# Kernel tuning notes

Hardware: AMD Instinct MI355X
Metric: run time of the kernel (lower is better)

## Reference

```python
"""Hybrid bidirectional encoder trunk: 2 layers of macaron-SwiGLU + parallel head groups
(LongNet-style dilated sliding-window attention  ||  windowed GQA with per-head sink),
T5 relative-position bias shared by all layers, RMSNorm pre-norm, final RMSNorm.

Inputs:  x_prompt (BATCH, SEQ, D_MODEL), x_sample (DEC_BATCH, DEC_SEQ, D_MODEL), weights.
Outputs: (y_prompt (BATCH, SEQ, D_MODEL), y_sample (DEC_BATCH, DEC_SEQ, D_MODEL)).
"""
import jax, jax.numpy as jnp
from jax import lax
import numpy as np

D_MODEL = 1024
BATCH = 16
SEQ = 4096
DEPTH = 2
DEC_BATCH = 4
DEC_SEQ = 4096

HEAD_DIM = 64
N_HEADS_A = 8
N_HEADS_B = 8
N_KV_B = 2
MIX_WIDTH = (N_HEADS_A + N_HEADS_B) * HEAD_DIM
DILATED_PAIRS = ((128, 1), (512, 4), (2048, 16))
WINDOW_B = 128
D_FF = 2816
N_BUCKETS = 32
MAX_DISTANCE = 1024
EPS = 1e-6
NEG_INF = -1e30
IN_WIDTHS = (N_HEADS_A * HEAD_DIM, N_HEADS_A * HEAD_DIM, N_HEADS_A * HEAD_DIM,
             N_HEADS_B * HEAD_DIM, N_KV_B * HEAD_DIM, N_KV_B * HEAD_DIM)
W_IN_COLS = sum(IN_WIDTHS)


def rms_norm(x, g):
    x32 = x.astype(jnp.float32)
    y = x32 * lax.rsqrt(jnp.mean(x32 * x32, axis=-1, keepdims=True) + EPS)
    return (y * g.astype(jnp.float32)).astype(x.dtype)


def swiglu(x, w_gate, w_up, w_down):
    return (jax.nn.silu(x @ w_gate) * (x @ w_up)) @ w_down


def _rel_bucket(rel):
    nb = N_BUCKETS // 2
    max_exact = nb // 2
    n = np.abs(rel)
    large = max_exact + (np.log(np.maximum(n, 1).astype(np.float32) / max_exact)
                         / np.log(MAX_DISTANCE / max_exact) * (nb - max_exact)).astype(np.int32)
    large = np.minimum(large, nb - 1)
    return ((rel > 0).astype(np.int32) * nb + np.where(n < max_exact, n, large)).astype(np.int32)


def _band_bias(rel_table, head_lo, n_heads, win, dilation):
    qq = np.arange(win)[:, None]
    kk = np.arange(3 * win)[None, :]
    bucket = jnp.asarray(_rel_bucket((kk - win - qq) * dilation))
    b = rel_table[:, head_lo:head_lo + n_heads][bucket]
    return jnp.transpose(b, (2, 0, 1))


def band_attention(q, k, v, bias, win, sink=None):
    """Bidirectional banded attention |i-j| <= win, computed in blocks of win queries
    against the 3*win keys of the neighbouring blocks.
    q: (B, L, Hq, dh); k, v: (B, L, Hk, dh); bias: (Hq, win, 3win); sink: (Hq,) or None.
    Returns o (B, L, Hq, dh) and log-sum-exp (B, L, Hq) in float32."""
    B, L, Hq, dh = q.shape
    Hk = k.shape[2]
    G = Hq // Hk
    nblk = -(-L // win)
    Lp = nblk * win
    qp = jnp.pad(q, ((0, 0), (0, Lp - L), (0, 0), (0, 0))).reshape(B, nblk, win, Hk, G, dh)
    pad_kv = ((0, 0), (win, Lp - L + win), (0, 0), (0, 0))

    def blocks3(t):
        t = jnp.pad(t, pad_kv).reshape(B, nblk + 2, win, Hk, dh)
        return jnp.concatenate([t[:, :-2], t[:, 1:-1], t[:, 2:]], axis=2)

    kb, vb = blocks3(k), blocks3(v)
    s = jnp.einsum('bnqhgd,bnkhd->bnhgqk', qp, kb, preferred_element_type=jnp.float32) * (dh ** -0.5)
    s = s + bias.reshape(Hk, G, win, 3 * win).astype(jnp.float32)
    qq = np.arange(win)[:, None]
    kk = np.arange(3 * win)[None, :]
    band = np.abs(kk - win - qq) <= win
    kpos = np.arange(nblk)[:, None] * win + kk - win
    inside = (kpos >= 0) & (kpos < L)
    mask = jnp.asarray(band[None, :, :] & inside[:, None, :])
    s = jnp.where(mask[None, :, None, None], s, NEG_INF)
    m = jnp.max(s, axis=-1)
    if sink is not None:
        sink_l = sink.astype(jnp.float32).reshape(Hk, G, 1)
        m = jnp.maximum(m, sink_l)
    p = jnp.exp(s - m[..., None])
    denom = jnp.sum(p, axis=-1)
    if sink is not None:
        denom = denom + jnp.exp(sink_l - m)
    o = jnp.einsum('bnhgqk,bnkhd->bnqhgd', (p / denom[..., None]).astype(v.dtype), vb)
    o = o.reshape(B, Lp, Hq, dh)[:, :L]
    lse = jnp.transpose(m + jnp.log(denom), (0, 1, 4, 2, 3)).reshape(B, Lp, Hq)[:, :L]
    return o, lse


def dilated_attention(q, k, v, rel_table):
    """LongNet mixture of dilations, bidirectional: for each (window, dilation) pair every
    query attends to positions i + d*t, |d*t| <= window/2, keys gathered by stride
    (residue classes mod d); branch outputs combined with weights proportional to their
    softmax denominators. q, k, v: (B, S, H, dh)."""
    B, S, H, dh = q.shape
    outs, lses = [], []
    for window, d in DILATED_PAIRS:
        win = window // (2 * d)

        def to_sub(t):
            return jnp.transpose(t.reshape(B, S // d, d, H, dh), (0, 2, 1, 3, 4)).reshape(B * d, S // d, H, dh)

        bias = _band_bias(rel_table, 0, H, win, d)
        o, lse = band_attention(to_sub(q), to_sub(k), to_sub(v), bias, win)
        outs.append(jnp.transpose(o.reshape(B, d, S // d, H, dh), (0, 2, 1, 3, 4)).reshape(B, S, H, dh))
        lses.append(jnp.transpose(lse.reshape(B, d, S // d, H), (0, 2, 1, 3)).reshape(B, S, H))
    w = jax.nn.softmax(jnp.stack(lses, axis=0), axis=0)
    return jnp.einsum('ibsh,ibshd->bshd', w.astype(q.dtype), jnp.stack(outs, axis=0))


def encoder_layer(x, rel_table, ffn1_norm, ffn1_w_gate, ffn1_w_up, ffn1_w_down,
                  attn_norm, w_in, w_out, sink,
                  ffn2_norm, ffn2_w_gate, ffn2_w_up, ffn2_w_down):
    B, S, _ = x.shape
    x = x + 0.5 * swiglu(rms_norm(x, ffn1_norm), ffn1_w_gate, ffn1_w_up, ffn1_w_down)
    h = rms_norm(x, attn_norm)
    proj = h @ w_in
    offsets = np.cumsum(IN_WIDTHS)[:-1].tolist()
    qa, ka, va, qb, kb, vb = jnp.split(proj, offsets, axis=-1)
    qa = qa.reshape(B, S, N_HEADS_A, HEAD_DIM)
    ka = ka.reshape(B, S, N_HEADS_A, HEAD_DIM)
    va = va.reshape(B, S, N_HEADS_A, HEAD_DIM)
    qb = qb.reshape(B, S, N_HEADS_B, HEAD_DIM)
    kb = kb.reshape(B, S, N_KV_B, HEAD_DIM)
    vb = vb.reshape(B, S, N_KV_B, HEAD_DIM)
    oa = dilated_attention(qa, ka, va, rel_table)
    bias_b = _band_bias(rel_table, N_HEADS_A, N_HEADS_B, WINDOW_B, 1)
    ob, _ = band_attention(qb, kb, vb, bias_b, WINDOW_B, sink)
    o = jnp.concatenate([oa.reshape(B, S, -1), ob.reshape(B, S, -1)], axis=-1)
    x = x + o @ w_out
    x = x + 0.5 * swiglu(rms_norm(x, ffn2_norm), ffn2_w_gate, ffn2_w_up, ffn2_w_down)
    return x


def trunk(x, rel_table, ffn1_norm, ffn1_w_gate, ffn1_w_up, ffn1_w_down,
          attn_norm, w_in, w_out, sink,
          ffn2_norm, ffn2_w_gate, ffn2_w_up, ffn2_w_down, final_norm):
    for l in range(DEPTH):
        x = encoder_layer(x, rel_table, ffn1_norm[l], ffn1_w_gate[l], ffn1_w_up[l], ffn1_w_down[l],
                          attn_norm[l], w_in[l], w_out[l], sink[l],
                          ffn2_norm[l], ffn2_w_gate[l], ffn2_w_up[l], ffn2_w_down[l])
    return rms_norm(x, final_norm)


def setup_inputs(seed: int = 0) -> dict:
    key = jax.random.key(seed)
    ks = jax.random.split(key, 17)
    f32 = jnp.float32
    nrm = lambda k, shape, scale: jax.random.normal(k, shape, f32) * scale
    gain = lambda k, shape: 1.0 + 0.02 * jax.random.normal(k, shape, f32)
    return {
        'x_prompt': jax.random.normal(ks[0], (BATCH, SEQ, D_MODEL), f32),
        'x_sample': jax.random.normal(ks[1], (DEC_BATCH, DEC_SEQ, D_MODEL), f32),
        'rel_table': nrm(ks[2], (N_BUCKETS, N_HEADS_A + N_HEADS_B), 0.5),
        'ffn1_norm': gain(ks[3], (DEPTH, D_MODEL)),
        'ffn1_w_gate': nrm(ks[4], (DEPTH, D_MODEL, D_FF), D_MODEL ** -0.5),
        'ffn1_w_up': nrm(ks[5], (DEPTH, D_MODEL, D_FF), D_MODEL ** -0.5),
        'ffn1_w_down': nrm(ks[6], (DEPTH, D_FF, D_MODEL), D_FF ** -0.5),
        'attn_norm': gain(ks[7], (DEPTH, D_MODEL)),
        'w_in': nrm(ks[8], (DEPTH, D_MODEL, W_IN_COLS), D_MODEL ** -0.5),
        'w_out': nrm(ks[9], (DEPTH, MIX_WIDTH, D_MODEL), MIX_WIDTH ** -0.5),
        'sink': nrm(ks[10], (DEPTH, N_HEADS_B), 0.5),
        'ffn2_norm': gain(ks[11], (DEPTH, D_MODEL)),
        'ffn2_w_gate': nrm(ks[12], (DEPTH, D_MODEL, D_FF), D_MODEL ** -0.5),
        'ffn2_w_up': nrm(ks[13], (DEPTH, D_MODEL, D_FF), D_MODEL ** -0.5),
        'ffn2_w_down': nrm(ks[14], (DEPTH, D_FF, D_MODEL), D_FF ** -0.5),
        'final_norm': gain(ks[15], (D_MODEL,)),
    }


def reference(x_prompt, x_sample, rel_table, ffn1_norm, ffn1_w_gate, ffn1_w_up, ffn1_w_down,
              attn_norm, w_in, w_out, sink,
              ffn2_norm, ffn2_w_gate, ffn2_w_up, ffn2_w_down, final_norm):
    y_prompt = trunk(x_prompt, rel_table, ffn1_norm, ffn1_w_gate, ffn1_w_up, ffn1_w_down,
                     attn_norm, w_in, w_out, sink,
                     ffn2_norm, ffn2_w_gate, ffn2_w_up, ffn2_w_down, final_norm)
    y_sample = trunk(x_sample, rel_table, ffn1_norm, ffn1_w_gate, ffn1_w_up, ffn1_w_down,
                     attn_norm, w_in, w_out, sink,
                     ffn2_norm, ffn2_w_gate, ffn2_w_up, ffn2_w_down, final_norm)
    return (y_prompt, y_sample)
```

## Files before the change

### kernel.hip

```cpp
#include <hip/hip_runtime.h>
#include <hip/hip_cooperative_groups.h>
#include <cstdio>
#include <cstdint>
namespace cg = cooperative_groups;

#ifndef MK_PER_PHASE
#define MK_PER_PHASE 0
#endif

#define LAS __attribute__((address_space(3)))
typedef unsigned short bf16_t;
typedef short bf16x8 __attribute__((ext_vector_type(8)));
typedef float f32x4 __attribute__((ext_vector_type(4)));
typedef float f32x16 __attribute__((ext_vector_type(16)));
typedef unsigned u32x4 __attribute__((ext_vector_type(4)));
typedef unsigned u32x2 __attribute__((ext_vector_type(2)));
typedef short s16x4 __attribute__((ext_vector_type(4)));

constexpr int T = 81920, TP = 65536, DM = 1024, FF = 2816, NQKV = 2304, SEQ = 4096, NSEQ = 20;
constexpr float EPS = 1e-6f, LOG2E = 1.4426950408889634f;
constexpr float QSCALE = 0.125f * LOG2E;

constexpr size_t MiB = 1u << 20;
constexpr size_t WS_SS = 1 * MiB;
// ... 45 lines not shown
#pragma unroll
                for (int n = 0; n < 2; ++n)
#pragma unroll
                    for (int j = 0; j < 4; ++j) {
                        const float g = acc[ai][0][m][n][j] * rs, up = acc[ai][1][m][n][j] * rs;
                        const float e = __builtin_amdgcn_exp2f(-g * LOG2E);
                        hv[n * 4 + j] = g * __builtin_amdgcn_rcpf(1.0f + e) * up;
                    }
                u32x4 w; w.x = cvt_pk_bf16(hv[0], hv[1]); w.y = cvt_pk_bf16(hv[2], hv[3]); w.z = cvt_pk_bf16(hv[4], hv[5]); w.w = cvt_pk_bf16(hv[6], hv[7]);
                *(u32x4*)(H + (size_t)row * FF + col0) = w;
            }
    }
};
struct EpiQKV {
    static constexpr bool PERM = true;
    bf16_t* P; const float* ss;
    __device__ __forceinline__ void operator()(const f32x4 (&acc)[2][2][4][2], const Unit& u, int wr, int wc, int fr, int fq) const {
        const int row0 = u.pm * BM + wr * 64 + fr; const int col0 = u.pn * BM + wc * 32 + 8 * fq;
        const float cs = (u.pn < 2 || u.pn == 6 || u.pn == 7) ? QSCALE : 1.0f;
#pragma unroll
        for (int ai = 0; ai < 2; ++ai)
#pragma unroll
            for (int m = 0; m < 4; ++m) {
                const int row = row0 + ai * HALF + m * 16;
                const float rs = __builtin_amdgcn_rsqf(ss[row] * (1.0f / 1024.0f) + EPS) * cs;
#pragma unroll
                for (int bj = 0; bj < 2; ++bj) {
                    const f32x4 v0 = acc[ai][bj][m][0] * rs, v1 = acc[ai][bj][m][1] * rs;
                    u32x4 w; w.x = cvt_pk_bf16(v0[0], v0[1]); w.y = cvt_pk_bf16(v0[2], v0[3]); w.z = cvt_pk_bf16(v1[0], v1[1]); w.w = cvt_pk_bf16(v1[2], v1[3]);
                    *(u32x4*)(P + (size_t)row * NQKV + col0 + bj * HALF) = w;
                }
            }
    }
};
struct EpiRes {
    static constexpr bool PERM = true;
    const float* srcA; const float* srcB; float* out; bf16_t* xb; float* ssn; float alpha;
    __device__ __forceinline__ void operator()(const f32x4 (&acc)[2][2][4][2], const Unit& u, int wr, int wc, int fr, int fq) const {
        const int row0 = u.pm * BM + wr * 64 + fr; const int col0 = u.pn * BM + wc * 32 + 8 * fq;
#pragma unroll
        for (int ai = 0; ai < 2; ++ai)
#pragma unroll
            for (int m = 0; m < 4; ++m) {
                const int row = row0 + ai * HALF + m * 16;
                const float* src = (row >= TP) ? srcB + (size_t)(row - TP) * DM : srcA + (size_t)row * DM;
                const size_t off = (size_t)row * DM + col0;
                float s = 0.f;
#pragma unroll
                for (int bj = 0; bj < 2; ++bj) {
                    f32x4 a = *(const f32x4*)(src + col0 + bj * HALF), b = *(const f32x4*)(src + col0 + bj * HALF + 4);
                    a = a + acc[ai][bj][m][0] * alpha; b = b + acc[ai][bj][m][1] * alpha;
                    *(f32x4*)(out + off + bj * HALF) = a; *(f32x4*)(out + off + bj * HALF + 4) = b;
                    u32x4 w; w.x = cvt_pk_bf16(a[0], a[1]); w.y = cvt_pk_bf16(a[2], a[3]); w.z = cvt_pk_bf16(b[0], b[1]); w.w = cvt_pk_bf16(b[2], b[3]);
                    *(u32x4*)(xb + off + bj * HALF) = w;
                    s += (a[0] * a[0] + a[1] * a[1]) + (a[2] * a[2] + a[3] * a[3]) + (b[0] * b[0] + b[1] * b[1]) + (b[2] * b[2] + b[3] * b[3]);
                }
                s += __shfl_xor(s, 16); s += __shfl_xor(s, 32);
                if (fq == 0) atomicAdd(ssn + row, s);
                asm volatile("" ::: "memory");
            }
    }
};

template <class Epi, class Sched>
__device__ __forceinline__ void gemm_phase(LAS unsigned char* lds, const int tid, const Gemm g, const Sched& S, const Epi& E) {
    const int wid = __builtin_amdgcn_readfirstlane(tid >> 6), lane = tid & 63, wr = wid >> 2, wc = wid & 3, fr = lane & 15, fq = lane >> 4;
    const int K = g.K, nt = K / BK;
    unsigned voffA[2], voffB[2];
#pragma unroll
    for (int i = 0; i < 2; ++i) { int R, C; stage_rc(tid * 16 + i * 8192, R, C); const int Rb = Epi::PERM ? ((R & ~31) + perm32(R & 31)) : R;
        voffA[i] = (unsigned)(R * K + C) * 2u; voffB[i] = (unsigned)(Rb * K + C) * 2u; }
    const size_t kstep = (size_t)(BK * 2);
    const size_t hstep = (size_t)HALF * K * 2;
    const size_t tstep = 2 * hstep;
    const unsigned ldsw = (unsigned)wid * 1024u;
    const int aoff = lds_byte(wr * 64 + fr, fq * 8), boff = lds_byte(wc * 32 + fr, fq * 8);
#define PG8_SA(b, h) (((b) * 2 + (h)) * HTB)
#define PG8_SB(b, h) ((4 + (b) * 2 + (h)) * HTB)
#define PG8_STAGE(bufoff, gbase, voff) do { _Pragma("unroll") for (int _i = 0; _i < 2; ++_i) \
        __builtin_amdgcn_global_load_lds((const unsigned*)((const char*)(gbase) + (voff)[_i]), (LAS unsigned*)(lds + (bufoff) + ldsw + _i * 8192), 16, 0, 0); } while (0)
#define PG8_LDA(dst, b, h) do { _Pragma("unroll") for (int m = 0; m < 4; ++m) _Pragma("unroll") for (int k = 0; k < 2; ++k) dst[m][k] = *(const LAS bf16x8*)(lds + PG8_SA(b, h) + aoff + m * 2048 + k * 1024); } while (0)
#define PG8_LDB(dst, b, h) do { _Pragma("unroll") for (int n = 0; n < 2; ++n) _Pragma("unroll") for (int k = 0; k < 2; ++k) dst[n][k] = *(const LAS bf16x8*)(lds + PG8_SB(b, h) + boff + n * 2048 + k * 1024); } while (0)
#define PG8_MMA(ai, bj, At, Bt) do { __builtin_amdgcn_s_setprio(1); _Pragma("unroll") for (int m = 0; m < 4; ++m) _Pragma("unroll") for (int n = 0; n < 2; ++n) _Pragma("unroll") for (int k = 0; k < 2; ++k) \
        acc[ai][bj][m][n] = __builtin_amdgcn_mfma_f32_16x16x32_bf16(Bt[n][k], At[m][k], acc[ai][bj][m][n], 0, 0, 0); __builtin_amdgcn_s_setprio(0); } while (0)
#define PG8_WAIT_V(n) asm volatile("s_waitcnt vmcnt(" #n ")" ::: "memory")
#define PG8_WAIT_L(n) asm volatile("s_waitcnt lgkmcnt(" #n ")" ::: "memory")
#define PG8_BAR __builtin_amdgcn_s_barrier()
#define PG8_SCHED __builtin_amdgcn_sched_barrier(0)
    Unit cur, nxt; int ui = 0;
    if (!S.next(0, cur)) return;
    f32x4 acc[2][2][4][2];
#pragma unroll
    for (int a = 0; a < 2; ++a)
#pragma unroll
        for (int b = 0; b < 2; ++b)
#pragma unroll
            for (int m = 0; m < 4; ++m)
#pragma unroll
                for (int n = 0; n < 2; ++n) acc[a][b][m][n] = (f32x4){0.f, 0.f, 0.f, 0.f};
    bf16x8 At[4][2], B0[2][2], B1[2][2];
    const char* cA = (const char*)g.A + (size_t)cur.pm * tstep; const char* cB = (const char*)g.Bt + (size_t)cur.pn * tstep;
    PG8_STAGE(PG8_SB(0, 0), cB, voffB); PG8_STAGE(PG8_SB(0, 1), cB + hstep, voffB); PG8_STAGE(PG8_SA(0, 0), cA, voffA); PG8_STAGE(PG8_SA(0, 1), cA + hstep, voffA);
    if (wr == 1) PG8_BAR;
    PG8_WAIT_V(2); PG8_BAR;
    PG8_STAGE(PG8_SB(1, 0), cB + kstep, voffB); PG8_STAGE(PG8_SA(1, 0), cA + kstep, voffA); PG8_STAGE(PG8_SB(1, 1), cB + hstep + kstep, voffB);
    PG8_WAIT_V(6); PG8_BAR;
    for (;;) {
// ... 87 lines not shown
    if (threadIdx.x == 0) {
        unsigned* bar = b.bar;
        __builtin_amdgcn_s_waitcnt(0);
        unsigned nloc = b.st[0], nx = b.st[1];
        if (nloc == 0u) { xcd_barrier_complete(bar, b.x, nloc, nx); b.st[0] = nloc; b.st[1] = nx; }
        const unsigned old = xb_add(&bar[XB_XSUB(b.x)], 1u);
        const unsigned gen = old / nloc;
        if (old + 1u == (gen + 1u) * nloc) {
            __builtin_amdgcn_fence(__ATOMIC_RELEASE, "agent");
            asm volatile("s_waitcnt vmcnt(0)" ::: "memory");
            const unsigned og = xb_add(&bar[XB_TOP], 1u);
            const unsigned tg = og / nx;
            if (og + 1u == (tg + 1u) * nx) xb_add(&bar[XB_TOPGEN], 1u);
            else XB_SPIN(xb_ld(&bar[XB_TOPGEN]) == tg, bar);
            __builtin_amdgcn_fence(__ATOMIC_ACQUIRE, "agent");
            xb_add(&bar[XB_XGEN(b.x)], 1u);
            asm volatile("s_waitcnt vmcnt(0)" ::: "memory");
        } else {
            XB_SPIN(xb_ld(&bar[XB_XGEN(b.x)]) == gen, bar);
            __builtin_amdgcn_fence(__ATOMIC_ACQUIRE, "agent");
            asm volatile("s_waitcnt vmcnt(0)" ::: "memory");
        }
    }
    __syncthreads();
}


__device__ __forceinline__ float wave_sum(float v) {
#pragma unroll
    for (int o = 1; o < 64; o <<= 1) v += __shfl_xor(v, o);
    return v;
}
__device__ __forceinline__ unsigned pk2(float lo, float hi) { return pg8::cvt_pk_bf16(lo, hi); }
__device__ __forceinline__ int rel_bucket(int rel) {
    const int n = rel < 0 ? -rel : rel;
    const int v = n < 8 ? n : 8 + (n >= 15) + (n >= 27) + (n >= 50) + (n >= 91) + (n >= 166) + (n >= 305) + (n >= 559);
    return (rel > 0 ? 16 : 0) + v;
}

__device__ __forceinline__ void transpose_item(const float* W, int K, int N, const float* gain, bf16_t* WT, int mode, LAS float* scr, int item, int lane) {
    const int nblk = N / 32, kb = item / nblk, nb = item % nblk, k0 = 64 * kb, n0 = 32 * nb;
#pragma unroll 8
    for (int i = 0; i < 32; ++i) { const int kk = 2 * i + (lane >> 5); float w = W[(size_t)(k0 + kk) * N + n0 + (lane & 31)]; if (gain) w *= gain[k0 + kk]; scr[kk * 33 + (lane & 31)] = w; }
    asm volatile("s_waitcnt lgkmcnt(0)" ::: "memory");
    const int c = lane & 7;
    const int d0 = (mode == 0) ? n0 : ((n0 >> 7) * 256 + (n0 & 127) + (mode == 2 ? 128 : 0));
#pragma unroll
    for (int j = 0; j < 4; ++j) { const int n = (lane >> 3) + 8 * j; const LAS float* s = scr + (8 * c) * 33 + n;
        u32x4 o; o.x = pk2(s[0 * 33], s[1 * 33]); o.y = pk2(s[2 * 33], s[3 * 33]); o.z = pk2(s[4 * 33], s[5 * 33]); o.w = pk2(s[6 * 33], s[7 * 33]);
        *(u32x4*)(WT + (size_t)(d0 + n) * K + k0 + 8 * c) = o; }
    asm volatile("s_waitcnt lgkmcnt(0)" ::: "memory");
}

constexpr int ATT_TB_OFF = 73728, ATT_TB_N = 384;
constexpr int ATT_V_OFF = 36864;
template <bool DIL>
__device__ __forceinline__ void attn_unit(LAS unsigned char* lds, const int tid, const bf16_t* proj, const float* rel, const float* sink, bf16_t* obuf, unsigned char* ws, int u) {
    constexpr int PPK = DIL ? 32 : 8;
    constexpr int NIT = DIL ? 4 : 1;
    constexpr int KS = DIL ? 528 : 144;
    constexpr int VS = DIL ? 576 : 192;
    constexpr int WIN = DIL ? 64 : 128;
    constexpr int KFIRST = -WIN;
    constexpr int NCH = DIL ? 3 : 5;
    const int lane = tid & 63, wid = __builtin_amdgcn_readfirstlane(tid >> 6);
    const int hl = wid >> 1, qh = wid & 1, r = lane & 31, h = lane >> 5;
    int b, br = 0, sh = 0, rho = 0, q0, Ls, qcol, kcol, vcol, bhead, ocol; bf16_t* op; long ostride;
    if (DIL) {
        const int hg = u & 1, blk = (u >> 1) & 63, rest = u >> 7; br = rest % 3; b = rest / 3; sh = 2 * br;
        const int nb = 64 >> sh; rho = blk >> (6 - sh); q0 = 64 * (blk & (nb - 1)); Ls = SEQ >> sh;
        qcol = hg * 256; kcol = 512 + hg * 256; vcol = 1024 + hg * 256; bhead = hg * 4; ocol = hg * 256;
        op = (br == 2) ? (bf16_t*)(ws + WS_OP2) : (bf16_t*)(ws + WS_XB + (size_t)br * OP_BYTES); ostride = 512;
    } else {
        const int kvh = u & 1, tile = (u >> 1) & 63; b = u >> 7; q0 = 64 * tile; Ls = SEQ;
        qcol = 1536 + kvh * 256; kcol = 2048 + kvh * 64; vcol = 2176 + kvh * 64; bhead = 8 + kvh * 4; ocol = 512 + kvh * 256;
        op = obuf; ostride = 1024;
    }
    const int d = 1 << sh;
    const size_t tok0 = (size_t)b * SEQ + rho;
    const size_t tstride = (size_t)d * NQKV;
    LAS float* tb = (LAS float*)(lds + ATT_TB_OFF);
    __syncthreads();
    for (int e = tid; e < 4 * ATT_TB_N; e += 512) {
        const int hh = e / ATT_TB_N, idx = e % ATT_TB_N, delta = idx - 191;
        float v = -1e30f;
        if (delta >= -WIN && delta <= WIN) v = rel[rel_bucket(delta * d) * 16 + bhead + hh] * LOG2E;
        tb[e] = v;
    }
    bf16x8 qf[4];
    {
        const bf16_t* qrow = proj + (tok0 + (size_t)(q0 + 32 * qh + r) * d) * NQKV + qcol + hl * 64 + 8 * h;
#pragma unroll
        for (int s = 0; s < 4; ++s) qf[s] = *(const bf16x8*)(qrow + 16 * s);
    }
    int c_lo = 0, c_hi = NCH - 1;
    while (q0 + KFIRST + 64 * c_lo < 0) ++c_lo;
    while (q0 + KFIRST + 64 * c_hi >= Ls) --c_hi;
    u32x4 kreg[NIT], vreg[NIT];
    const bf16_t* kbase = proj + tok0 * NQKV;
#define ATT_PREFETCH(c) do { const int ks0 = q0 + KFIRST + 64 * (c); _Pragma("unroll") for (int i = 0; i < NIT; ++i) { const int p = tid + 512 * i, key = p / PPK, hc = p % PPK; \
        const bf16_t* src = kbase + (size_t)(ks0 + key) * tstride + hc * 8; kreg[i] = *(const u32x4*)(src + kcol); vreg[i] = *(const u32x4*)(src + vcol); } } while (0)
    ATT_PREFETCH(c_lo);
    float m_run, l_run;
    if (DIL) { m_run = -1e30f; l_run = 0.f; } else { m_run = sink[(bhead - 8) + hl] * LOG2E; l_run = (h == 0) ? 1.0f : 0.0f; }
    f32x16 o0, o1;
#pragma unroll
    for (int i = 0; i < 16; ++i) { o0[i] = 0.f; o1[i] = 0.f; }
    const int hlk = DIL ? hl : 0;
    const LAS unsigned char* kread = lds + r * KS + hlk * 128 + 16 * h;
    const LAS unsigned char* vread = lds + ATT_V_OFF + (4 * h + ((lane & 15) >> 2)) * VS + (hlk * 64 + 16 * ((lane >> 4) & 1) + 4 * (lane & 3)) * 2;
    for (int c = c_lo; c <= c_hi; ++c) {
        __syncthreads();
#pragma unroll
        for (int i = 0; i < NIT; ++i) { const int p = tid + 512 * i, key = p / PPK, hc = p % PPK;
            *(LAS u32x4*)(lds + key * KS + hc * 16) = kreg[i]; *(LAS u32x4*)(lds + ATT_V_OFF + key * VS + hc * 16) = vreg[i]; }
        __syncthreads();
        if (c < c_hi) ATT_PREFETCH(c + 1);
        f32x16 x0, x1;
#pragma unroll
        for (int i = 0; i < 16; ++i) { x0[i] = 0.f; x1[i] = 0.f; }
#pragma unroll
        for (int s = 0; s < 4; ++s) {
            const bf16x8 a0 = *(const LAS bf16x8*)(kread + s * 32), a1 = *(const LAS bf16x8*)(kread + 32 * KS + s * 32);
            x0 = __builtin_amdgcn_mfma_f32_32x32x16_bf16(a0, qf[s], x0, 0, 0, 0);
            x1 = __builtin_amdgcn_mfma_f32_32x32x16_bf16(a1, qf[s], x1, 0, 0, 0);
        }
        const LAS float* tbp = tb + hl * ATT_TB_N + (KFIRST + 64 * c + 191 + 4 * h - 32 * qh - r);
        float mx = -1e30f;
#pragma unroll
        for (int i = 0; i < 16; ++i) { const int ko = (i & 3) + 8 * (i >> 2); x0[i] += tbp[ko]; x1[i] += tbp[32 + ko]; mx = fmaxf(mx, fmaxf(x0[i], x1[i])); }
        mx = fmaxf(mx, __shfl_xor(mx, 32));
        const float m_new = fmaxf(m_run, mx), alpha = __builtin_amdgcn_exp2f(m_run - m_new); m_run = m_new;
        float rsum = 0.f;
#pragma unroll
        for (int i = 0; i < 16; ++i) { x0[i] = __builtin_amdgcn_exp2f(x0[i] - m_new); x1[i] = __builtin_amdgcn_exp2f(x1[i] - m_new); rsum += x0[i] + x1[i]; }
        l_run = l_run * alpha + rsum;
#pragma unroll
        for (int i = 0; i < 16; ++i) { o0[i] *= alpha; o1[i] *= alpha; }
#pragma unroll
        for (int kb = 0; kb < 2; ++kb)
#pragma unroll
            for (int s = 0; s < 2; ++s) {
                u32x4 pw;
                if (kb == 0) { pw.x = pk2(x0[8 * s + 0], x0[8 * s + 1]); pw.y = pk2(x0[8 * s + 2], x0[8 * s + 3]); pw.z = pk2(x0[8 * s + 4], x0[8 * s + 5]); pw.w = pk2(x0[8 * s + 6], x0[8 * s + 7]); }
                else         { pw.x = pk2(x1[8 * s + 0], x1[8 * s + 1]); pw.y = pk2(x1[8 * s + 2], x1[8 * s + 3]); pw.z = pk2(x1[8 * s + 4], x1[8 * s + 5]); pw.w = pk2(x1[8 * s + 6], x1[8 * s + 7]); }
                const bf16x8 pb = __builtin_bit_cast(bf16x8, pw);
                const LAS unsigned char* vp = vread + (32 * kb + 16 * s) * VS;
                const s16x4 lo0 = __builtin_bit_cast(s16x4, __builtin_amdgcn_ds_read_tr16_b64_v4i16((LAS s16x4*)(vp)));
                const s16x4 hi0 = __builtin_bit_cast(s16x4, __builtin_amdgcn_ds_read_tr16_b64_v4i16((LAS s16x4*)(vp + 8 * VS)));
                const s16x4 lo1 = __builtin_bit_cast(s16x4, __builtin_amdgcn_ds_read_tr16_b64_v4i16((LAS s16x4*)(vp + 64)));
                const s16x4 hi1 = __builtin_bit_cast(s16x4, __builtin_amdgcn_ds_read_tr16_b64_v4i16((LAS s16x4*)(vp + 64 + 8 * VS)));
                const bf16x8 va0 = (bf16x8){lo0[0], lo0[1], lo0[2], lo0[3], hi0[0], hi0[1], hi0[2], hi0[3]};
                const bf16x8 va1 = (bf16x8){lo1[0], lo1[1], lo1[2], lo1[3], hi1[0], hi1[1], hi1[2], hi1[3]};
                o0 = __builtin_amdgcn_mfma_f32_32x32x16_bf16(va0, pb, o0, 0, 0, 0);
                o1 = __builtin_amdgcn_mfma_f32_32x32x16_bf16(va1, pb, o1, 0, 0, 0);
            }
    }
#undef ATT_PREFETCH
    const float l_tot = l_run + __shfl_xor(l_run, 32);
    const float inv = 1.0f / l_tot;
    const size_t tok = tok0 + (size_t)(q0 + 32 * qh + r) * d;
    bf16_t* orow = op + tok * ostride + ocol + hl * 64 + 4 * h;
#pragma unroll
    for (int g4 = 0; g4 < 4; ++g4) {
        u32x2 w0, w1;
        w0.x = pk2(o0[4 * g4 + 0] * inv, o0[4 * g4 + 1] * inv); w0.y = pk2(o0[4 * g4 + 2] * inv, o0[4 * g4 + 3] * inv);
        w1.x = pk2(o1[4 * g4 + 0] * inv, o1[4 * g4 + 1] * inv); w1.y = pk2(o1[4 * g4 + 2] * inv, o1[4 * g4 + 3] * inv);
        *(u32x2*)(orow + 8 * g4) = w0; *(u32x2*)(orow + 32 + 8 * g4) = w1;
    }
    if (DIL && h == 0) { float* lse = (float*)(ws + WS_LSE); lse[((size_t)br * T + tok) * 8 + bhead + hl] = m_run + __builtin_amdgcn_logf(l_tot); }
}

struct Args { const float* in[16]; float* out; unsigned char* ws; int ph_lo, ph_hi, coop, pad; };
constexpr int LDS_BYTES = 147456;
constexpr int N_PHASES = 18;

__global__ void __launch_bounds__(512, 2) fwd_mega(Args args) {
    extern __shared__ __attribute__((aligned(16))) unsigned char lds_raw[];
    LAS unsigned char* lds = (LAS unsigned char*)lds_raw;
    cg::grid_group grid = cg::this_grid();
    const int ph_hi = args.ph_hi, coop = args.coop;
    if (threadIdx.x < 2) ((LAS unsigned*)(lds + LDS_BARST_OFF))[threadIdx.x] = 0u;
    __syncthreads();
    XcdBarrier xbar; xbar.bar = (unsigned*)(args.ws + WS_BAR); xbar.x = 0; xbar.st = (volatile LAS unsigned*)(lds + LDS_BARST_OFF);
    bool posted = false;
    for (int ph = args.ph_lo; ph < ph_hi; ++ph) {
        int tid = threadIdx.x; asm volatile("" : "+v"(tid));
        int bidx = blockIdx.x; asm volatile("" : "+s"(bidx));
        const __attribute__((address_space(4))) Args* ap = (const __attribute__((address_space(4))) Args*)__builtin_amdgcn_kernarg_segment_ptr(); asm volatile("" : "+s"(ap));
        const int lane = tid & 63, wave = __builtin_amdgcn_readfirstlane(tid >> 6);
        const int G = gridDim.x, gw = bidx * 8 + wave, NGW = G * 8;
        unsigned char* ws = ap->ws;
        float* ssb = (float*)(ws + WS_SS);
        bf16_t* XB = (bf16_t*)(ws + WS_XB); bf16_t* OB = (bf16_t*)(ws + WS_O); bf16_t* HB = (bf16_t*)(ws + WS_H);
        float* out = ap->out;
        if (ph == 0) {
            LAS float* scr = (LAS float*)(lds + wave * 16384);
            constexpr int I_GU = (DM / 64) * (FF / 32), I_DN = (FF / 64) * (DM / 32), I_IN = (DM / 64) * (NQKV / 32), I_WO = (DM / 64) * (DM / 32);
            constexpr int I_LAYER = 4 * I_GU + 2 * I_DN + I_IN + I_WO;
            for (int it = gw; it < 2 * I_LAYER; it += NGW) {
                const int l = it / I_LAYER; int rr = it % I_LAYER;
                unsigned char* wl = ws + WS_W + (size_t)l * WL_BYTES;
                if (rr < I_GU) { transpose_item(ap->in[4] + (size_t)l * DM * FF, DM, FF, ap->in[3] + l * DM, (bf16_t*)(wl + WL_W1A), 1, scr, rr, lane); continue; } rr -= I_GU;
                if (rr < I_GU) { transpose_item(ap->in[5] + (size_t)l * DM * FF, DM, FF, ap->in[3] + l * DM, (bf16_t*)(wl + WL_W1A), 2, scr, rr, lane); continue; } rr -= I_GU;
                if (rr < I_DN) { transpose_item(ap->in[6] + (size_t)l * FF * DM, FF, DM, nullptr, (bf16_t*)(wl + WL_W2A), 0, scr, rr, lane); continue; } rr -= I_DN;
                if (rr < I_GU) { transpose_item(ap->in[12] + (size_t)l * DM * FF, DM, FF, ap->in[11] + l * DM, (bf16_t*)(wl + WL_W1B), 1, scr, rr, lane); continue; } rr -= I_GU;
                if (rr < I_GU) { transpose_item(ap->in[13] + (size_t)l * DM * FF, DM, FF, ap->in[11] + l * DM, (bf16_t*)(wl + WL_W1B), 2, scr, rr, lane); continue; } rr -= I_GU;
                if (rr < I_DN) { transpose_item(ap->in[14] + (size_t)l * FF * DM, FF, DM, nullptr, (bf16_t*)(wl + WL_W2B), 0, scr, rr, lane); continue; } rr -= I_DN;
                if (rr < I_IN) { transpose_item(ap->in[8] + (size_t)l * DM * NQKV, DM, NQKV, ap->in[7] + l * DM, (bf16_t*)(wl + WL_WIN), 0, scr, rr, lane); continue; } rr -= I_IN;
                transpose_item(ap->in[9] + (size_t)l * DM * DM, DM, DM, nullptr, (bf16_t*)(wl + WL_WO), 0, scr, rr, lane);
            }
            for (int row = gw; row < T; row += NGW) {
                const float* src = (row >= TP) ? ap->in[1] + (size_t)(row - TP) * DM : ap->in[0] + (size_t)row * DM;
                const f32x4* xr = (const f32x4*)src + lane; f32x4 v[4]; float s = 0.f;
#pragma unroll
                for (int j = 0; j < 4; ++j) { v[j] = xr[64 * j]; s += (v[j][0] * v[j][0] + v[j][1] * v[j][1]) + (v[j][2] * v[j][2] + v[j][3] * v[j][3]); }
                s = wave_sum(s);
                u32x2* o8 = (u32x2*)(XB + (size_t)row * DM) + lane;
#pragma unroll
                for (int j = 0; j < 4; ++j) { u32x2 w; w.x = pk2(v[j][0], v[j][1]); w.y = pk2(v[j][2], v[j][3]); o8[64 * j] = w; }
                if (lane == 0) ssb[row] = s;
            }
            for (int i = bidx * 512 + tid; i < 6 * T; i += G * 512) ssb[T + i] = 0.f;
            if (bidx == 0) { unsigned* bw = (unsigned*)(ws + WS_BAR); for (int i = tid; i < XCD_BAR_WORDS; i += 512) bw[i] = 0u; }
        } else if (ph == N_PHASES - 1) {
            const float* ss = ssb + 6 * (size_t)T; const float* gf = ap->in[15];
            f32x4 gv[4];
#pragma unroll
            for (int j = 0; j < 4; ++j) gv[j] = ((const f32x4*)gf)[lane + 64 * j];
            for (int row = gw; row < T; row += NGW) {
                const float rs = __builtin_amdgcn_rsqf(ss[row] * (1.0f / 1024.0f) + EPS);
                f32x4* xr = (f32x4*)(out + (size_t)row * DM) + lane;
#pragma unroll
                for (int j = 0; j < 4; ++j) { f32x4 v = xr[64 * j]; v = v * rs * gv[j]; xr[64 * j] = v; }
            }
        } else {
            const int l = (ph - 1) >> 3, k = (ph - 1) & 7;
            unsigned char* wl = ws + WS_W + (size_t)l * WL_BYTES;
            if (k == 0 || k == 6) {
                const float* ss = ssb + (size_t)(3 * l + (k == 0 ? 0 : 2)) * T;
                pg8::Gemm g{XB, (const bf16_t*)(wl + (k == 0 ? WL_W1A : WL_W1B)), T, 2 * FF, DM};
                pg8::StaticOrder S; S.init(T, 2 * FF, G, bidx);
                pg8::EpiSwiGLU E{HB, ss};
                pg8::gemm_phase<pg8::EpiSwiGLU, pg8::StaticOrder>(lds, tid, g, S, E);
            } else if (k == 1 || k == 7 || k == 5) {
                const bool first = (l == 0 && k == 1);
                const float* sA = first ? ap->in[0] : out; const float* sB = first ? ap->in[1] : out + (size_t)TP * DM;
                float* ssn = ssb + (size_t)(3 * l + (k == 1 ? 1 : (k == 5 ? 2 : 3))) * T;
                if (k == 5) {
                    pg8::Gemm g{OB, (const bf16_t*)(wl + WL_WO), T, DM, DM};
                    pg8::StaticOrder S; S.init(T, DM, G, bidx);
                    pg8::EpiRes E{sA, sB, out, XB, ssn, 1.0f};
                    pg8::gemm_phase<pg8::EpiRes, pg8::StaticOrder>(lds, tid, g, S, E);
                } else {
                    pg8::Gemm g{HB, (const bf16_t*)(wl + (k == 1 ? WL_W2A : WL_W2B)), T, DM, FF};
                    pg8::StaticOrder S; S.init(T, DM, G, bidx);
                    pg8::EpiRes E{sA, sB, out, XB, ssn, 0.5f};
                    pg8::gemm_phase<pg8::EpiRes, pg8::StaticOrder>(lds, tid, g, S, E);
                }
            } else if (k == 2) {
                const float* ss = ssb + (size_t)(3 * l + 1) * T;
                pg8::Gemm g{XB, (const bf16_t*)(wl + WL_WIN), T, NQKV, DM};
                pg8::StaticOrder S; S.init(T, NQKV, G, bidx);
                pg8::EpiQKV E{HB, ss};
                pg8::gemm_phase<pg8::EpiQKV, pg8::StaticOrder>(lds, tid, g, S, E);
            } else if (k == 3) {
                const float* rel = ap->in[2]; const float* sink = ap->in[10] + l * 8;
                for (int i = bidx; i < 2560 + 7680; i += G) {
                    if (i < 2560) attn_unit<false>(lds, tid, HB, rel, sink, OB, ws, i);
                    else attn_unit<true>(lds, tid, HB, rel, sink, OB, ws, i - 2560);
                }
                __syncthreads();
            } else {
                const float* lse = (const float*)(ws + WS_LSE);
                const bf16_t* p0 = (const bf16_t*)(ws + WS_XB); const bf16_t* p1 = (const bf16_t*)(ws + WS_XB + OP_BYTES); const bf16_t* p2 = (const bf16_t*)(ws + WS_OP2);
                for (size_t idx = (size_t)bidx * 512 + tid; idx < (size_t)T * 64; idx += (size_t)G * 512) {
                    const size_t tok = idx >> 6; const int hd = (int)(idx >> 3) & 7, c8 = (int)idx & 7;
                    const float l0 = lse[tok * 8 + hd], l1 = lse[((size_t)T + tok) * 8 + hd], l2 = lse[((size_t)2 * T + tok) * 8 + hd];
                    const float mx = fmaxf(l0, fmaxf(l1, l2));
                    float w0 = __builtin_amdgcn_exp2f(l0 - mx), w1 = __builtin_amdgcn_exp2f(l1 - mx), w2 = __builtin_amdgcn_exp2f(l2 - mx);
                    const float inv = 1.0f / (w0 + w1 + w2); w0 *= inv; w1 *= inv; w2 *= inv;
                    const size_t off = tok * 512 + hd * 64 + c8 * 8;
                    const u32x4 a = *(const u32x4*)(p0 + off), bq = *(const u32x4*)(p1 + off), cq = *(const u32x4*)(p2 + off);
                    u32x4 o;
#pragma unroll
                    for (int j = 0; j < 4; ++j) {
                        const float a_lo = __uint_as_float(a[j] << 16), a_hi = __uint_as_float(a[j] & 0xffff0000u);
                        const float b_lo = __uint_as_float(bq[j] << 16), b_hi = __uint_as_float(bq[j] & 0xffff0000u);
                        const float c_lo = __uint_as_float(cq[j] << 16), c_hi = __uint_as_float(cq[j] & 0xffff0000u);
                        o[j] = pk2(w0 * a_lo + w1 * b_lo + w2 * c_lo, w0 * a_hi + w1 * b_hi + w2 * c_hi);
                    }
                    *(u32x4*)(OB + tok * 1024 + hd * 64 + c8 * 8) = o;
                }
            }
        }
        if (ph + 1 < ph_hi && coop) {
            if (!posted) { grid.sync(); xbar = xcd_barrier_post((unsigned*)(args.ws + WS_BAR), (volatile LAS unsigned*)(lds + LDS_BARST_OFF)); posted = true; }
            else xcd_barrier(xbar);
        }
    }
}

extern "C" void kernel_launch(void* const* d_in, const int* in_sizes, int n_in, void* d_out, int out_size, void* d_ws, size_t ws_size, hipStream_t stream) {
    static int grid = 0;
    if (grid == 0) {
        if (n_in != 16 || out_size != T * DM || ws_size < WS_END) { fprintf(stderr, "kernel_launch: unexpected shapes (n_in %d out %d ws %zu)\n", n_in, out_size, ws_size); grid = -1; return; }
        int dev = 0, cus = 0, per_cu = 0;
        hipGetDevice(&dev); hipDeviceGetAttribute(&cus, hipDeviceAttributeMultiprocessorCount, dev);
        if (hipFuncSetAttribute((const void*)fwd_mega, hipFuncAttributeMaxDynamicSharedMemorySize, LDS_BYTES) != hipSuccess) { fprintf(stderr, "kernel_launch: hipFuncSetAttribute failed\n"); grid = -1; return; }
        if (hipOccupancyMaxActiveBlocksPerMultiprocessor(&per_cu, (const void*)fwd_mega, 512, LDS_BYTES) != hipSuccess || per_cu < 1) per_cu = 1;
        (void)hipGetLastError();
        grid = cus * per_cu;
    }
    if (grid < 0) return;
    Args a{};
    for (int i = 0; i < 16; ++i) a.in[i] = (const float*)d_in[i];
    a.out = (float*)d_out; a.ws = (unsigned char*)d_ws;
#if MK_PER_PHASE
    for (int ph = 0; ph < N_PHASES; ++ph) {
        a.ph_lo = ph; a.ph_hi = ph + 1; a.coop = 0;
        hipLaunchKernelGGL(fwd_mega, dim3(grid), dim3(512), LDS_BYTES, stream, a);
    }
#else
    a.ph_lo = 0; a.ph_hi = N_PHASES; a.coop = 1;
    void* kargs[] = {&a};
    hipError_t e = hipLaunchCooperativeKernel((const void*)fwd_mega, dim3(grid), dim3(512), kargs, LDS_BYTES, stream);
    if (e != hipSuccess) fprintf(stderr, "cooperative launch failed: %s (grid %d)\n", hipGetErrorString(e), grid);
#endif
}
```

Baseline: 8.449 ms.

## Pipeline attention units per block, preload bias tables, widen combine, skip dead bf16 store

Attention work is now processed as a persistent stream per block. The next unit's Q and first K/V chunk are prefetched during the last chunk of the current unit, and bias tables are built once per head selection instead of once per unit. All three dilation-variant tables are kept in LDS. Relative bias is loaded straight into the MFMA accumulator, unit assignment is remapped across XCDs, the LSE combine loop handles 16 elements per thread, and the final residual epilogue skips its unused bf16 copy. Risks are extra registers for the next-unit prefetch and the changed ordering of work across blocks.

```diff
diff --git a/kernel.hip b/kernel.hip
--- a/kernel.hip
+++ b/kernel.hip
@@ -121,7 +121,7 @@
                     a = a + acc[ai][bj][m][0] * alpha; b = b + acc[ai][bj][m][1] * alpha;
                     *(f32x4*)(out + off + bj * HALF) = a; *(f32x4*)(out + off + bj * HALF + 4) = b;
                     u32x4 w; w.x = cvt_pk_bf16(a[0], a[1]); w.y = cvt_pk_bf16(a[2], a[3]); w.z = cvt_pk_bf16(b[0], b[1]); w.w = cvt_pk_bf16(b[2], b[3]);
-                    *(u32x4*)(xb + off + bj * HALF) = w;
+                    if (xb) *(u32x4*)(xb + off + bj * HALF) = w;
                     s += (a[0] * a[0] + a[1] * a[1]) + (a[2] * a[2] + a[3] * a[3]) + (b[0] * b[0] + b[1] * b[1]) + (b[2] * b[2] + b[3] * b[3]);
                 }
                 s += __shfl_xor(s, 16); s += __shfl_xor(s, 32);
@@ -315,91 +315,91 @@
     asm volatile("s_waitcnt lgkmcnt(0)" ::: "memory");
 }
 
-constexpr int ATT_TB_OFF = 73728, ATT_TB_N = 384;
-constexpr int ATT_V_OFF = 36864;
+constexpr int ATT_V_OFF = 36864, ATT_TB_OFF = 73728, ATT_TB_N = 384, ATT_TB_VAR = 4 * ATT_TB_N;
+struct AttUnit { size_t tok0; int sh, q0, c_lo, c_hi, br, hsel; };
 template <bool DIL>
-__device__ __forceinline__ void attn_unit(LAS unsigned char* lds, const int tid, const bf16_t* proj, const float* rel, const float* sink, bf16_t* obuf, unsigned char* ws, int u) {
-    constexpr int PPK = DIL ? 32 : 8;
-    constexpr int NIT = DIL ? 4 : 1;
-    constexpr int KS = DIL ? 528 : 144;
-    constexpr int VS = DIL ? 576 : 192;
-    constexpr int WIN = DIL ? 64 : 128;
-    constexpr int KFIRST = -WIN;
-    constexpr int NCH = DIL ? 3 : 5;
+__device__ __forceinline__ AttUnit att_decode(int u) {
+    AttUnit p;
+    if (DIL) {
+        const int blk = (u >> 1) & 63, rest = u >> 7; p.hsel = u & 1; p.br = rest % 3; const int b = rest / 3; p.sh = 2 * p.br;
+        const int nb = 64 >> p.sh, rho = blk >> (6 - p.sh); p.q0 = 64 * (blk & (nb - 1));
+        p.tok0 = (size_t)b * SEQ + rho;
+        const int Ls = SEQ >> p.sh; p.c_lo = (p.q0 == 0) ? 1 : 0; p.c_hi = (p.q0 + 64 >= Ls) ? 1 : 2;
+    } else {
+        p.hsel = u & 1; const int tile = (u >> 1) & 63, b = u >> 7; p.q0 = 64 * tile; p.br = 0; p.sh = 0; p.tok0 = (size_t)b * SEQ;
+        p.c_lo = (p.q0 >= 128) ? 0 : (p.q0 >= 64 ? 1 : 2); p.c_hi = (p.q0 + 192 <= SEQ) ? 4 : (p.q0 + 128 <= SEQ ? 3 : 2);
+    }
+    return p;
+}
+__device__ __forceinline__ void att_fill_table(LAS float* tb, const float* rel, int variant, int hsel, int tid) {
+    const int win = variant == 0 ? 128 : 64, d = variant == 0 ? 1 : (1 << (2 * (variant - 1))), bhead = variant == 0 ? 8 + 4 * hsel : 4 * hsel;
+    for (int e = tid; e < ATT_TB_VAR; e += 512) {
+        const int hh = e / ATT_TB_N, idx = e % ATT_TB_N, delta = idx - 191;
+        float v = -1e30f;
+        if (delta >= -win && delta <= win) v = rel[rel_bucket(delta * d) * 16 + bhead + hh] * LOG2E;
+        tb[variant * ATT_TB_VAR + e] = v;
+    }
+}
+template <bool DIL>
+__device__ __forceinline__ void attn_stream(LAS unsigned char* lds, const int tid, const bf16_t* proj, const float* rel, const float* sink, bf16_t* obuf, unsigned char* ws,
+                                            int i, const int i_end, const int G, const int ubase) {
+    if (i >= i_end) return;
+    constexpr int PPK = DIL ? 32 : 8, NIT = DIL ? 4 : 1, KS = DIL ? 528 : 144, VS = DIL ? 576 : 192, KFIRST = DIL ? -64 : -128;
     const int lane = tid & 63, wid = __builtin_amdgcn_readfirstlane(tid >> 6);
     const int hl = wid >> 1, qh = wid & 1, r = lane & 31, h = lane >> 5;
-    int b, br = 0, sh = 0, rho = 0, q0, Ls, qcol, kcol, vcol, bhead, ocol; bf16_t* op; long ostride;
-    if (DIL) {
-        const int hg = u & 1, blk = (u >> 1) & 63, rest = u >> 7; br = rest % 3; b = rest / 3; sh = 2 * br;
-        const int nb = 64 >> sh; rho = blk >> (6 - sh); q0 = 64 * (blk & (nb - 1)); Ls = SEQ >> sh;
-        qcol = hg * 256; kcol = 512 + hg * 256; vcol = 1024 + hg * 256; bhead = hg * 4; ocol = hg * 256;
-        op = (br == 2) ? (bf16_t*)(ws + WS_OP2) : (bf16_t*)(ws + WS_XB + (size_t)br * OP_BYTES); ostride = 512;
-    } else {
-        const int kvh = u & 1, tile = (u >> 1) & 63; b = u >> 7; q0 = 64 * tile; Ls = SEQ;
-        qcol = 1536 + kvh * 256; kcol = 2048 + kvh * 64; vcol = 2176 + kvh * 64; bhead = 8 + kvh * 4; ocol = 512 + kvh * 256;
-        op = obuf; ostride = 1024;
-    }
-    const int d = 1 << sh;
-    const size_t tok0 = (size_t)b * SEQ + rho;
-    const size_t tstride = (size_t)d * NQKV;
     LAS float* tb = (LAS float*)(lds + ATT_TB_OFF);
+    AttUnit cur = att_decode<DIL>(i - ubase), nxt = cur;
+    int hsel = cur.hsel;
     __syncthreads();
-    for (int e = tid; e < 4 * ATT_TB_N; e += 512) {
-        const int hh = e / ATT_TB_N, idx = e % ATT_TB_N, delta = idx - 191;
-        float v = -1e30f;
-        if (delta >= -WIN && delta <= WIN) v = rel[rel_bucket(delta * d) * 16 + bhead + hh] * LOG2E;
-        tb[e] = v;
-    }
-    bf16x8 qf[4];
-    {
-        const bf16_t* qrow = proj + (tok0 + (size_t)(q0 + 32 * qh + r) * d) * NQKV + qcol + hl * 64 + 8 * h;
-#pragma unroll
-        for (int s = 0; s < 4; ++s) qf[s] = *(const bf16x8*)(qrow + 16 * s);
-    }
-    int c_lo = 0, c_hi = NCH - 1;
-    while (q0 + KFIRST + 64 * c_lo < 0) ++c_lo;
-    while (q0 + KFIRST + 64 * c_hi >= Ls) --c_hi;
-    u32x4 kreg[NIT], vreg[NIT];
-    const bf16_t* kbase = proj + tok0 * NQKV;
-#define ATT_PREFETCH(c) do { const int ks0 = q0 + KFIRST + 64 * (c); _Pragma("unroll") for (int i = 0; i < NIT; ++i) { const int p = tid + 512 * i, key = p / PPK, hc = p % PPK; \
-        const bf16_t* src = kbase + (size_t)(ks0 + key) * tstride + hc * 8; kreg[i] = *(const u32x4*)(src + kcol); vreg[i] = *(const u32x4*)(src + vcol); } } while (0)
-    ATT_PREFETCH(c_lo);
-    float m_run, l_run;
-    if (DIL) { m_run = -1e30f; l_run = 0.f; } else { m_run = sink[(bhead - 8) + hl] * LOG2E; l_run = (h == 0) ? 1.0f : 0.0f; }
-    f32x16 o0, o1;
-#pragma unroll
-    for (int i = 0; i < 16; ++i) { o0[i] = 0.f; o1[i] = 0.f; }
+    if (DIL) { att_fill_table(tb, rel, 1, hsel, tid); att_fill_table(tb, rel, 2, hsel, tid); att_fill_table(tb, rel, 3, hsel, tid); } else att_fill_table(tb, rel, 0, hsel, tid);
     const int hlk = DIL ? hl : 0;
     const LAS unsigned char* kread = lds + r * KS + hlk * 128 + 16 * h;
     const LAS unsigned char* vread = lds + ATT_V_OFF + (4 * h + ((lane & 15) >> 2)) * VS + (hlk * 64 + 16 * ((lane >> 4) & 1) + 4 * (lane & 3)) * 2;
-    for (int c = c_lo; c <= c_hi; ++c) {
+    u32x4 kreg[NIT], vreg[NIT];
+    bf16x8 qf[4], qn[4];
+#define ATT_COLS(P) const int qcol = DIL ? (P).hsel * 256 : 1536 + (P).hsel * 256, kcol = DIL ? 512 + (P).hsel * 256 : 2048 + (P).hsel * 64, vcol = DIL ? 1024 + (P).hsel * 256 : 2176 + (P).hsel * 64
+#define ATT_PREFETCH(P, c) do { ATT_COLS(P); (void)qcol; const int ks0 = (P).q0 + KFIRST + 64 * (c); const bf16_t* kb_ = proj + (P).tok0 * NQKV; const size_t ts_ = (size_t)NQKV << (P).sh; \
+        _Pragma("unroll") for (int it = 0; it < NIT; ++it) { const int p = tid + 512 * it, key = p / PPK, hc = p % PPK; \
+        const bf16_t* src = kb_ + (size_t)(ks0 + key) * ts_ + hc * 8; kreg[it] = *(const u32x4*)(src + kcol); vreg[it] = *(const u32x4*)(src + vcol); } } while (0)
+#define ATT_LOADQ(P, Q) do { ATT_COLS(P); (void)kcol; (void)vcol; const bf16_t* qrow = proj + ((P).tok0 + ((size_t)((P).q0 + 32 * qh + r) << (P).sh)) * NQKV + qcol + hl * 64 + 8 * h; \
+        _Pragma("unroll") for (int s_ = 0; s_ < 4; ++s_) Q[s_] = *(const bf16x8*)(qrow + 16 * s_); } while (0)
+    ATT_LOADQ(cur, qf);
+    int c = cur.c_lo;
+    ATT_PREFETCH(cur, c);
+    float m_run, l_run; f32x16 o0, o1;
+#define ATT_INIT(P) do { if (DIL) { m_run = -1e30f; l_run = 0.f; } else { m_run = sink[4 * (P).hsel + hl] * LOG2E; l_run = (h == 0) ? 1.0f : 0.0f; } \
+        _Pragma("unroll") for (int i_ = 0; i_ < 16; ++i_) { o0[i_] = 0.f; o1[i_] = 0.f; } } while (0)
+    ATT_INIT(cur);
+    for (;;) {
         __syncthreads();
 #pragma unroll
-        for (int i = 0; i < NIT; ++i) { const int p = tid + 512 * i, key = p / PPK, hc = p % PPK;
-            *(LAS u32x4*)(lds + key * KS + hc * 16) = kreg[i]; *(LAS u32x4*)(lds + ATT_V_OFF + key * VS + hc * 16) = vreg[i]; }
+        for (int it = 0; it < NIT; ++it) { const int p = tid + 512 * it, key = p / PPK, hc = p % PPK;
+            *(LAS u32x4*)(lds + key * KS + hc * 16) = kreg[it]; *(LAS u32x4*)(lds + ATT_V_OFF + key * VS + hc * 16) = vreg[it]; }
         __syncthreads();
-        if (c < c_hi) ATT_PREFETCH(c + 1);
+        const bool last_chunk = (c == cur.c_hi), has_next = (i + G < i_end);
+        if (!last_chunk) ATT_PREFETCH(cur, c + 1);
+        else if (has_next) { nxt = att_decode<DIL>(i + G - ubase); ATT_PREFETCH(nxt, nxt.c_lo); ATT_LOADQ(nxt, qn); }
         f32x16 x0, x1;
-#pragma unroll
-        for (int i = 0; i < 16; ++i) { x0[i] = 0.f; x1[i] = 0.f; }
+        const LAS float* tbp = tb + (DIL ? 1 + cur.br : 0) * ATT_TB_VAR + hl * ATT_TB_N + (KFIRST + 64 * c + 191 + 4 * h - 32 * qh - r);
+#pragma unroll
+        for (int i_ = 0; i_ < 16; ++i_) { const int ko = (i_ & 3) + 8 * (i_ >> 2); x0[i_] = tbp[ko]; x1[i_] = tbp[32 + ko]; }
 #pragma unroll
         for (int s = 0; s < 4; ++s) {
             const bf16x8 a0 = *(const LAS bf16x8*)(kread + s * 32), a1 = *(const LAS bf16x8*)(kread + 32 * KS + s * 32);
             x0 = __builtin_amdgcn_mfma_f32_32x32x16_bf16(a0, qf[s], x0, 0, 0, 0);
             x1 = __builtin_amdgcn_mfma_f32_32x32x16_bf16(a1, qf[s], x1, 0, 0, 0);
         }
-        const LAS float* tbp = tb + hl * ATT_TB_N + (KFIRST + 64 * c + 191 + 4 * h - 32 * qh - r);
         float mx = -1e30f;
 #pragma unroll
-        for (int i = 0; i < 16; ++i) { const int ko = (i & 3) + 8 * (i >> 2); x0[i] += tbp[ko]; x1[i] += tbp[32 + ko]; mx = fmaxf(mx, fmaxf(x0[i], x1[i])); }
+        for (int i_ = 0; i_ < 16; ++i_) mx = fmaxf(mx, fmaxf(x0[i_], x1[i_]));
         mx = fmaxf(mx, __shfl_xor(mx, 32));
         const float m_new = fmaxf(m_run, mx), alpha = __builtin_amdgcn_exp2f(m_run - m_new); m_run = m_new;
         float rsum = 0.f;
 #pragma unroll
-        for (int i = 0; i < 16; ++i) { x0[i] = __builtin_amdgcn_exp2f(x0[i] - m_new); x1[i] = __builtin_amdgcn_exp2f(x1[i] - m_new); rsum += x0[i] + x1[i]; }
+        for (int i_ = 0; i_ < 16; ++i_) { x0[i_] = __builtin_amdgcn_exp2f(x0[i_] - m_new); x1[i_] = __builtin_amdgcn_exp2f(x1[i_] - m_new); rsum += x0[i_] + x1[i_]; }
         l_run = l_run * alpha + rsum;
 #pragma unroll
-        for (int i = 0; i < 16; ++i) { o0[i] *= alpha; o1[i] *= alpha; }
+        for (int i_ = 0; i_ < 16; ++i_) { o0[i_] *= alpha; o1[i_] *= alpha; }
 #pragma unroll
         for (int kb = 0; kb < 2; ++kb)
 #pragma unroll
@@ -418,20 +418,36 @@
                 o0 = __builtin_amdgcn_mfma_f32_32x32x16_bf16(va0, pb, o0, 0, 0, 0);
                 o1 = __builtin_amdgcn_mfma_f32_32x32x16_bf16(va1, pb, o1, 0, 0, 0);
             }
-    }
+        if (!last_chunk) { ++c; continue; }
+        {
+            const float l_tot = l_run + __shfl_xor(l_run, 32);
+            const float inv = 1.0f / l_tot;
+            const size_t tok = cur.tok0 + ((size_t)(cur.q0 + 32 * qh + r) << cur.sh);
+            bf16_t* op = DIL ? ((cur.br == 2) ? (bf16_t*)(ws + WS_OP2) : (bf16_t*)(ws + WS_XB + (size_t)cur.br * OP_BYTES)) : obuf;
+            bf16_t* orow = op + tok * (DIL ? 512 : 1024) + (DIL ? cur.hsel * 256 : 512 + cur.hsel * 256) + hl * 64 + 4 * h;
+#pragma unroll
+            for (int g4 = 0; g4 < 4; ++g4) {
+                u32x2 w0, w1;
+                w0.x = pk2(o0[4 * g4 + 0] * inv, o0[4 * g4 + 1] * inv); w0.y = pk2(o0[4 * g4 + 2] * inv, o0[4 * g4 + 3] * inv);
+                w1.x = pk2(o1[4 * g4 + 0] * inv, o1[4 * g4 + 1] * inv); w1.y = pk2(o1[4 * g4 + 2] * inv, o1[4 * g4 + 3] * inv);
+                *(u32x2*)(orow + 8 * g4) = w0; *(u32x2*)(orow + 32 + 8 * g4) = w1;
+            }
+            if (DIL && h == 0) { float* lse = (float*)(ws + WS_LSE); lse[((size_t)cur.br * T + tok) * 8 + 4 * cur.hsel + hl] = m_run + __builtin_amdgcn_logf(l_tot); }
+        }
+        if (!has_next) break;
+        i += G; cur = nxt; c = cur.c_lo;
+#pragma unroll
+        for (int s_ = 0; s_ < 4; ++s_) qf[s_] = qn[s_];
+        ATT_INIT(cur);
+        if (cur.hsel != hsel) {
+            hsel = cur.hsel; __syncthreads();
+            if (DIL) { att_fill_table(tb, rel, 1, hsel, tid); att_fill_table(tb, rel, 2, hsel, tid); att_fill_table(tb, rel, 3, hsel, tid); } else att_fill_table(tb, rel, 0, hsel, tid);
+        }
+    }
+#undef ATT_COLS
 #undef ATT_PREFETCH
-    const float l_tot = l_run + __shfl_xor(l_run, 32);
-    const float inv = 1.0f / l_tot;
-    const size_t tok = tok0 + (size_t)(q0 + 32 * qh + r) * d;
-    bf16_t* orow = op + tok * ostride + ocol + hl * 64 + 4 * h;
-#pragma unroll
-    for (int g4 = 0; g4 < 4; ++g4) {
-        u32x2 w0, w1;
-        w0.x = pk2(o0[4 * g4 + 0] * inv, o0[4 * g4 + 1] * inv); w0.y = pk2(o0[4 * g4 + 2] * inv, o0[4 * g4 + 3] * inv);
-        w1.x = pk2(o1[4 * g4 + 0] * inv, o1[4 * g4 + 1] * inv); w1.y = pk2(o1[4 * g4 + 2] * inv, o1[4 * g4 + 3] * inv);
-        *(u32x2*)(orow + 8 * g4) = w0; *(u32x2*)(orow + 32 + 8 * g4) = w1;
-    }
-    if (DIL && h == 0) { float* lse = (float*)(ws + WS_LSE); lse[((size_t)br * T + tok) * 8 + bhead + hl] = m_run + __builtin_amdgcn_logf(l_tot); }
+#undef ATT_LOADQ
+#undef ATT_INIT
 }
 
 struct Args { const float* in[16]; float* out; unsigned char* ws; int ph_lo, ph_hi, coop, pad; };
@@ -518,7 +534,7 @@
                 } else {
                     pg8::Gemm g{HB, (const bf16_t*)(wl + (k == 1 ? WL_W2A : WL_W2B)), T, DM, FF};
                     pg8::StaticOrder S; S.init(T, DM, G, bidx);
-                    pg8::EpiRes E{sA, sB, out, XB, ssn, 0.5f};
+                    pg8::EpiRes E{sA, sB, out, (l == 1 && k == 7) ? (bf16_t*)nullptr : XB, ssn, 0.5f};
                     pg8::gemm_phase<pg8::EpiRes, pg8::StaticOrder>(lds, tid, g, S, E);
                 }
             } else if (k == 2) {
@@ -529,31 +545,39 @@
                 pg8::gemm_phase<pg8::EpiQKV, pg8::StaticOrder>(lds, tid, g, S, E);
             } else if (k == 3) {
                 const float* rel = ap->in[2]; const float* sink = ap->in[10] + l * 8;
-                for (int i = bidx; i < 2560 + 7680; i += G) {
-                    if (i < 2560) attn_unit<false>(lds, tid, HB, rel, sink, OB, ws, i);
-                    else attn_unit<true>(lds, tid, HB, rel, sink, OB, ws, i - 2560);
+                {
+                    const int vcu = (G % 8 == 0) ? (bidx % 8) * (G / 8) + bidx / 8 : bidx;
+                    int iB = vcu, iD = vcu;
+                    while (iD < 2560) iD += G;
+                    attn_stream<false>(lds, tid, HB, rel, sink, OB, ws, iB, 2560, G, 0);
+                    attn_stream<true>(lds, tid, HB, rel, sink, OB, ws, iD, 2560 + 7680, G, 2560);
                 }
                 __syncthreads();
             } else {
                 const float* lse = (const float*)(ws + WS_LSE);
                 const bf16_t* p0 = (const bf16_t*)(ws + WS_XB); const bf16_t* p1 = (const bf16_t*)(ws + WS_XB + OP_BYTES); const bf16_t* p2 = (const bf16_t*)(ws + WS_OP2);
-                for (size_t idx = (size_t)bidx * 512 + tid; idx < (size_t)T * 64; idx += (size_t)G * 512) {
-                    const size_t tok = idx >> 6; const int hd = (int)(idx >> 3) & 7, c8 = (int)idx & 7;
+                for (size_t idx = (size_t)bidx * 512 + tid; idx < (size_t)T * 32; idx += (size_t)G * 512) {
+                    const size_t tok = idx >> 5; const int hd = (int)(idx >> 2) & 7, c16 = (int)idx & 3;
                     const float l0 = lse[tok * 8 + hd], l1 = lse[((size_t)T + tok) * 8 + hd], l2 = lse[((size_t)2 * T + tok) * 8 + hd];
+                    const size_t off = tok * 512 + hd * 64 + c16 * 16;
+                    u32x4 a[2], bq[2], cq[2];
+#pragma unroll
+                    for (int e = 0; e < 2; ++e) { a[e] = *(const u32x4*)(p0 + off + 8 * e); bq[e] = *(const u32x4*)(p1 + off + 8 * e); cq[e] = *(const u32x4*)(p2 + off + 8 * e); }
                     const float mx = fmaxf(l0, fmaxf(l1, l2));
                     float w0 = __builtin_amdgcn_exp2f(l0 - mx), w1 = __builtin_amdgcn_exp2f(l1 - mx), w2 = __builtin_amdgcn_exp2f(l2 - mx);
                     const float inv = 1.0f / (w0 + w1 + w2); w0 *= inv; w1 *= inv; w2 *= inv;
-                    const size_t off = tok * 512 + hd * 64 + c8 * 8;
-                    const u32x4 a = *(const u32x4*)(p0 + off), bq = *(const u32x4*)(p1 + off), cq = *(const u32x4*)(p2 + off);
-                    u32x4 o;
-#pragma unroll
-                    for (int j = 0; j < 4; ++j) {
-                        const float a_lo = __uint_as_float(a[j] << 16), a_hi = __uint_as_float(a[j] & 0xffff0000u);
-                        const float b_lo = __uint_as_float(bq[j] << 16), b_hi = __uint_as_float(bq[j] & 0xffff0000u);
-                        const float c_lo = __uint_as_float(cq[j] << 16), c_hi = __uint_as_float(cq[j] & 0xffff0000u);
-                        o[j] = pk2(w0 * a_lo + w1 * b_lo + w2 * c_lo, w0 * a_hi + w1 * b_hi + w2 * c_hi);
+#pragma unroll
+                    for (int e = 0; e < 2; ++e) {
+                        u32x4 o;
+#pragma unroll
+                        for (int j = 0; j < 4; ++j) {
+                            const float a_lo = __uint_as_float(a[e][j] << 16), a_hi = __uint_as_float(a[e][j] & 0xffff0000u);
+                            const float b_lo = __uint_as_float(bq[e][j] << 16), b_hi = __uint_as_float(bq[e][j] & 0xffff0000u);
+                            const float c_lo = __uint_as_float(cq[e][j] << 16), c_hi = __uint_as_float(cq[e][j] & 0xffff0000u);
+                            o[j] = pk2(w0 * a_lo + w1 * b_lo + w2 * c_lo, w0 * a_hi + w1 * b_hi + w2 * c_hi);
+                        }
+                        *(u32x4*)(OB + tok * 1024 + hd * 64 + c16 * 16 + 8 * e) = o;
                     }
-                    *(u32x4*)(OB + tok * 1024 + hd * 64 + c8 * 8) = o;
                 }
             }
         }
```

Measured after the change: 8.343 ms. No clear change (-1.3%).
